# Performance work log

Measured on AMD Instinct MI355X. Metric: run time of the kernel, lower is better.

Reference implementation:

```python
"""Bidirectional hybrid encoder trunk (Hymba-style parallel head groups), DEPTH layers.

Each layer:
  h = RMSNorm(x)
  one combined input projection h @ w_in -> columns partitioned into
    group A: windowed GQA (8 q heads, 2 kv heads, dim 64, +/-128 window, learned per-head sink logit)
    group B: differential attention (4 heads, q/k halves of dim 64, values of dim 128, learned lambda)
  QK-norm (per-head RMSNorm) + rotary (theta 1e4, full head dim) on all q/k
  group outputs concatenated over heads -> one output projection -> residual add
  h = RMSNorm(x); ConvGLU channel mixer: up-proj -> centred depthwise conv (width 3) on gate branch
    -> SiLU(gate) * value -> down-proj -> residual add
Input  x: (BATCH, SEQ, D_MODEL) float32; per-layer parameters stacked on a leading DEPTH axis.
Output:   (BATCH, SEQ, D_MODEL).
"""
import math
import jax, jax.numpy as jnp
from jax import lax
import numpy as np

D_MODEL = 1024
BATCH = 8
SEQ = 2048
DEPTH = 2

HEAD_DIM = 64
SWA_Q_HEADS = 8
SWA_KV_HEADS = 2
WINDOW = 128
BLOCK = 128
DIFF_HEADS = 4
DIFF_QK_DIM = 64
DIFF_V_DIM = 2 * DIFF_QK_DIM
D_FF = ((8 * D_MODEL // 3 + 127) // 128) * 128
CONV_WIDTH = 3
ROPE_THETA = 10000.0
EPS = 1e-6
NEG = -1e30

SWA_Q = SWA_Q_HEADS * HEAD_DIM
SWA_KV = SWA_KV_HEADS * HEAD_DIM
DIFF_Q = DIFF_HEADS * 2 * DIFF_QK_DIM
DIFF_V = DIFF_HEADS * DIFF_V_DIM
IN_COLS = SWA_Q + 2 * SWA_KV + 2 * DIFF_Q + DIFF_V
MIX_WIDTH = SWA_Q + DIFF_V


def rmsnorm(x, g):
    xf = x.astype(jnp.float32)
    y = xf * lax.rsqrt(jnp.mean(xf * xf, axis=-1, keepdims=True) + EPS)
    return (y * g.astype(jnp.float32)).astype(x.dtype)


def rope_tables(seq, dim):
    inv = 1.0 / (ROPE_THETA ** (jnp.arange(0, dim, 2, dtype=jnp.float32) / dim))
    ang = jnp.arange(seq, dtype=jnp.float32)[:, None] * inv[None, :]
    return jnp.cos(ang), jnp.sin(ang)


def apply_rope(x, cos, sin):
    x1, x2 = jnp.split(x.astype(jnp.float32), 2, axis=-1)
    c = cos[None, :, None, :]
    s = sin[None, :, None, :]
    return jnp.concatenate([x1 * c - x2 * s, x2 * c + x1 * s], axis=-1).astype(x.dtype)


def windowed_gqa_sink(q, k, v, sink):
    B, S, Hq, D = q.shape
    Hkv = k.shape[2]
    G = Hq // Hkv
    nb = S // BLOCK
    qb = q.reshape(B, nb, BLOCK, Hkv, G, D)

    def band(t):
        tp = jnp.pad(t, ((0, 0), (BLOCK, BLOCK), (0, 0), (0, 0)))
        tb = tp.reshape(B, nb + 2, BLOCK, Hkv, D)
        return jnp.concatenate([tb[:, :-2], tb[:, 1:-1], tb[:, 2:]], axis=2)

    kb, vb = band(k), band(v)
    scores = jnp.einsum('bnqhgd,bnkhd->bnhgqk', qb, kb,
                        preferred_element_type=jnp.float32) * (D ** -0.5)
    qpos = jnp.arange(nb)[:, None] * BLOCK + jnp.arange(BLOCK)[None, :]
    kpos = (jnp.arange(nb)[:, None] - 1) * BLOCK + jnp.arange(3 * BLOCK)[None, :]
    rel = kpos[:, None, :] - qpos[:, :, None]
    valid = (jnp.abs(rel) <= WINDOW) & (kpos[:, None, :] >= 0) & (kpos[:, None, :] < S)
    scores = jnp.where(valid[None, :, None, None], scores, NEG)
    sink_l = sink.astype(jnp.float32).reshape(Hkv, G)[None, None, :, :, None, None]
    m = jnp.maximum(jnp.max(scores, axis=-1, keepdims=True), sink_l)
    p = jnp.exp(scores - m)
    p = p / (jnp.sum(p, axis=-1, keepdims=True) + jnp.exp(sink_l - m))
    out = jnp.einsum('bnhgqk,bnkhd->bnqhgd', p.astype(v.dtype), vb)
    return out.reshape(B, S, Hq, D)


def diff_attention(q, k, v, lam):
    B, S, H, _, Dk = q.shape
    nb = S // BLOCK
    qb = jnp.moveaxis(q.reshape(B, nb, BLOCK, H, 2, Dk), 1, 0)
    scale = Dk ** -0.5

    def one_block(qi):
        s = jnp.einsum('bqhcd,bkhcd->bhcqk', qi, k,
                       preferred_element_type=jnp.float32) * scale
        p = jax.nn.softmax(s, axis=-1)
        w = p[:, :, 0] - lam * p[:, :, 1]
        return jnp.einsum('bhqk,bkhd->bqhd', w.astype(v.dtype), v)

    out = lax.map(one_block, qb)
    return jnp.moveaxis(out, 0, 1).reshape(B, S, H, v.shape[-1])


def centred_dwconv(x, w, b):
    S = x.shape[1]
    half = CONV_WIDTH // 2
    xp = jnp.pad(x, ((0, 0), (half, half), (0, 0)))
    out = b
    for j in range(CONV_WIDTH):
        out = out + xp[:, j:j + S, :] * w[j]
    return out


def setup_inputs(seed: int = 0) -> dict:
    key = jax.random.key(seed)
    ks = jax.random.split(key, 20)
    f32 = jnp.float32
    nrm = lambda k, shp, sc: jax.random.normal(k, shp, f32) * sc
    L = DEPTH
    return {
        "x": nrm(ks[0], (BATCH, SEQ, D_MODEL), 1.0),
        "g_attn": 1.0 + nrm(ks[1], (L, D_MODEL), 0.02),
        "w_in": nrm(ks[2], (L, D_MODEL, IN_COLS), D_MODEL ** -0.5),
        "qn_a": 1.0 + nrm(ks[3], (L, HEAD_DIM), 0.02),
        "kn_a": 1.0 + nrm(ks[4], (L, HEAD_DIM), 0.02),
        "sink": nrm(ks[5], (L, SWA_Q_HEADS), 0.5),
        "qn_b": 1.0 + nrm(ks[6], (L, DIFF_QK_DIM), 0.02),
        "kn_b": 1.0 + nrm(ks[7], (L, DIFF_QK_DIM), 0.02),
        "lq1": nrm(ks[8], (L, DIFF_QK_DIM), 0.1),
        "lk1": nrm(ks[9], (L, DIFF_QK_DIM), 0.1),
        "lq2": nrm(ks[10], (L, DIFF_QK_DIM), 0.1),
        "lk2": nrm(ks[11], (L, DIFF_QK_DIM), 0.1),
        "subln": 1.0 + nrm(ks[12], (L, DIFF_V_DIM), 0.02),
        "w_out": nrm(ks[13], (L, MIX_WIDTH, D_MODEL), MIX_WIDTH ** -0.5),
        "g_ffn": 1.0 + nrm(ks[14], (L, D_MODEL), 0.02),
        "w_up": nrm(ks[15], (L, D_MODEL, 2 * D_FF), D_MODEL ** -0.5),
        "conv_w": nrm(ks[16], (L, CONV_WIDTH, D_FF), CONV_WIDTH ** -0.5),
        "conv_b": nrm(ks[17], (L, D_FF), 0.02),
        "w_down": nrm(ks[18], (L, D_FF, D_MODEL), D_FF ** -0.5),
    }


def reference(x, g_attn, w_in, qn_a, kn_a, sink, qn_b, kn_b, lq1, lk1, lq2, lk2,
              subln, w_out, g_ffn, w_up, conv_w, conv_b, w_down):
    B, S, _ = x.shape
    cos_a, sin_a = rope_tables(S, HEAD_DIM)
    cos_b, sin_b = rope_tables(S, DIFF_QK_DIM)
    offs = np.cumsum([SWA_Q, SWA_KV, SWA_KV, DIFF_Q, DIFF_Q]).tolist()
    for l in range(DEPTH):
        lambda_init = 0.8 - 0.6 * math.exp(-0.3 * l)
        h = rmsnorm(x, g_attn[l])
        proj = jnp.einsum('bsd,dc->bsc', h, w_in[l])
        qa, ka, va, qb, kb, vb = jnp.split(proj, offs, axis=-1)
        qa = apply_rope(rmsnorm(qa.reshape(B, S, SWA_Q_HEADS, HEAD_DIM), qn_a[l]), cos_a, sin_a)
        ka = apply_rope(rmsnorm(ka.reshape(B, S, SWA_KV_HEADS, HEAD_DIM), kn_a[l]), cos_a, sin_a)
        va = va.reshape(B, S, SWA_KV_HEADS, HEAD_DIM)
        ya = windowed_gqa_sink(qa, ka, va, sink[l])
        qb = apply_rope(rmsnorm(qb.reshape(B, S, 2 * DIFF_HEADS, DIFF_QK_DIM), qn_b[l]), cos_b, sin_b)
        kb = apply_rope(rmsnorm(kb.reshape(B, S, 2 * DIFF_HEADS, DIFF_QK_DIM), kn_b[l]), cos_b, sin_b)
        qb = qb.reshape(B, S, DIFF_HEADS, 2, DIFF_QK_DIM)
        kb = kb.reshape(B, S, DIFF_HEADS, 2, DIFF_QK_DIM)
        vb = vb.reshape(B, S, DIFF_HEADS, DIFF_V_DIM)
        lam = (jnp.exp(jnp.sum(lq1[l].astype(jnp.float32) * lk1[l].astype(jnp.float32)))
               - jnp.exp(jnp.sum(lq2[l].astype(jnp.float32) * lk2[l].astype(jnp.float32)))
               + lambda_init)
        yb = diff_attention(qb, kb, vb, lam)
        yb = rmsnorm(yb, subln[l]) * (1.0 - lambda_init)
        y = jnp.concatenate([ya.reshape(B, S, SWA_Q), yb.reshape(B, S, DIFF_V)], axis=-1)
        x = x + jnp.einsum('bsm,md->bsd', y, w_out[l])
        h = rmsnorm(x, g_ffn[l])
        gate, val = jnp.split(jnp.einsum('bsd,df->bsf', h, w_up[l]), 2, axis=-1)
        gate = centred_dwconv(gate, conv_w[l], conv_b[l])
        x = x + jnp.einsum('bsf,fd->bsd', jax.nn.silu(gate) * val, w_down[l])
    return x
```

## Files before the change

kernel.hip:

```cpp
#include <hip/hip_runtime.h>
#include <hip/hip_cooperative_groups.h>
#include <cstdio>
#include <cstdint>
namespace cg = cooperative_groups;
namespace pg8 {
#define PG8_LAS __attribute__((address_space(3)))
typedef unsigned short bf16_t;
typedef short bf16x8 __attribute__((ext_vector_type(8)));
typedef float f32x4 __attribute__((ext_vector_type(4)));
typedef unsigned u32x4 __attribute__((ext_vector_type(4)));
constexpr int BM = 256, BK = 64, HALF = 128, HTB = HALF * BK * 2  , STAGE_BYTES = 8 * HTB, NXCD = 8, WGM = 8;

__host__ __device__ __forceinline__ int lds_byte(int r, int c) { const int st = (r >> 4) * 2 + (c >> 5), rr = r & 15, cc = c & 31, ob = rr * 64 + cc * 2; return st * 1024 + (ob ^ (((ob >> 9) & 1) << 5)); }
__host__ __device__ __forceinline__ void stage_rc(int b, int& R, int& C) { const int st = b / 1024, sb = b % 1024, swz = sb ^ (((sb >> 9) & 1) << 5); R = (st >> 1) * 16 + swz / 64; C = (st & 1) * 32 + (swz % 64) / 2; }
__host__ __device__ __forceinline__ int perm32(int rho) { const int n = rho >> 4, i = rho & 15; return 8 * (i >> 2) + 4 * n + (i & 3); }

struct Unit { int pm, pn; };
struct Gemm { const bf16_t* A; const bf16_t* Bt; int M, N, K; };

struct StaticOrder {
    int nM, nN, nwg, G, c;
    __host__ __device__ void init(int M, int N, int G_, int c_) { nM = M / BM; nN = N / BM; nwg = nM * nN; G = G_; c = c_; }
    __host__ __device__ bool next(int i, Unit& u) const {
        const long L = (long)i * G + c; if (L >= nwg) return false;
// ... 367 lines not shown
        for (int r = 0; r < 16; ++r) { s0[r] = __builtin_amdgcn_exp2f(s0[r]); s1[r] = __builtin_amdgcn_exp2f(s1[r]); ls += s0[r] + s1[r]; }
        l += ls;
        bf16x8 pf[4]; pf[0] = pack8(s0, 0); pf[1] = pack8(s0, 8); pf[2] = pack8(s1, 0); pf[3] = pack8(s1, 8);
        SCHED_FENCE();
#pragma unroll
        for (int ks = 0; ks < 4; ++ks) {
            if (ks < 3) {
#pragma unroll
                for (int db = 0; db < 4; ++db) { vl[(ks + 1) & 1][db] = rdtr(sb + vofs[db], (ks + 1) * 16 * 256); vh[(ks + 1) & 1][db] = rdtr(sb + vofs[db], (ks + 1) * 16 * 256 + 8 * 256); }
                LGKM_WAIT(8);
            } else { LGKM_WAIT(0); }
            SCHED_FENCE();
#pragma unroll
            for (int db = 0; db < 4; ++db) o[db] = MFMA32(VFRAG(vl[ks & 1][db], vh[ks & 1][db]), pf[ks], o[db]);
            SCHED_FENCE();
        }
        so_cur = (so_cur == 2 * DST3) ? 0 : so_cur + DST3; so_nxt2 = (so_nxt2 == 2 * DST3) ? 0 : so_nxt2 + DST3;
    }
#undef DDMA
    asm volatile("s_waitcnt vmcnt(0)" ::: "memory");
    __syncthreads();
    l += __shfl_xor(l, 32);
    const float inv = 1.f / l;
    LAS f32x4* xb = (LAS f32x4*)lds + rg * (16 * 64) + lane;
    if (c == 1) {
#pragma unroll
        for (int db = 0; db < 4; ++db)
#pragma unroll
            for (int r4 = 0; r4 < 4; ++r4) xb[(db * 4 + r4) * 64] = (f32x4){o[db][4 * r4], o[db][4 * r4 + 1], o[db][4 * r4 + 2], o[db][4 * r4 + 3]} * inv;
    }
    __syncthreads();
    if (c == 0) {
        float ss = 0.f;
#pragma unroll
        for (int db = 0; db < 4; ++db)
#pragma unroll
            for (int r4 = 0; r4 < 4; ++r4) { const f32x4 ot = xb[(db * 4 + r4) * 64];
#pragma unroll
                for (int e = 0; e < 4; ++e) { const float d = o[db][4 * r4 + e] * inv - lam * ot[e]; o[db][4 * r4 + e] = d; ss += d * d; } }
        ss += __shfl_xor(ss, 32);
        const float rs = rsqrtf(ss * (1.f / 128.f) + EPS) * outscale;
        bf16* yp = Y + rowQ * D + 512 + 128 * h + 4 * hi;
#pragma unroll
        for (int db = 0; db < 4; ++db)
#pragma unroll
            for (int r4 = 0; r4 < 4; ++r4) { const f32x4 gw = *(const f32x4*)(subln + 32 * db + 8 * r4 + 4 * hi);
                u32x2 wv; wv.x = cvt_pk_bf16(o[db][4 * r4] * rs * gw[0], o[db][4 * r4 + 1] * rs * gw[1]); wv.y = cvt_pk_bf16(o[db][4 * r4 + 2] * rs * gw[2], o[db][4 * r4 + 3] * rs * gw[3]);
                *(u32x2*)(yp + 32 * db + 8 * r4) = wv; }
    }
    __syncthreads();
}

__device__ __forceinline__ void swa_unit(LAS char* lds, const bf16* __restrict__ QKV, bf16* __restrict__ Y, int b, int kvh, int n, float Mb, const float* __restrict__ sink) {
    int tid = threadIdx.x; asm volatile("" : "+v"(tid)); const int lane = tid & 63, w = __builtin_amdgcn_readfirstlane(tid >> 6), q = lane & 31, hi = lane >> 5;
    const int head = kvh * 4 + (w >> 1), rb = (w & 1) * 64;
    const size_t rowQ = (size_t)b * S + n * 128 + rb + q;
    bf16x8 qf[2][4];
#pragma unroll
    for (int rg = 0; rg < 2; ++rg)
#pragma unroll
        for (int ds = 0; ds < 4; ++ds) qf[rg][ds] = *(const bf16x8*)(QKV + (rowQ + 32 * rg) * NIN + head * 64 + hi * 8 + ds * 16);
    const int lrow = tid >> 3, lcc = tid & 7;
    const long kp0 = (long)b * S + (long)(n - 1) * 128 + lrow;
    const bf16* kg = QKV + kp0 * NIN + 512 + kvh * 64 + lcc * 8;
    const bf16* vg = QKV + kp0 * NIN + 640 + kvh * 64 + lcc * 8;
    const int kdst = lrow * KROW + lcc * 16, vdst = 64 * KROW + lrow * VROWA + lcc * 16;
    u32x4 st0, st1;
#define ALOAD(t) do { const long o_ = (long)(t) * 64 * NIN; st0 = *(const u32x4*)(kg + o_); st1 = *(const u32x4*)(vg + o_); } while (0)
#define ASTORE(bo) do { *(LAS u32x4*)(lds + (bo) + kdst) = st0; *(LAS u32x4*)(lds + (bo) + vdst) = st1; } while (0)
    f32x16 o[2][2];
#pragma unroll
    for (int i = 0; i < 2; ++i)
#pragma unroll
        for (int j = 0; j < 2; ++j) o[i][j] = (f32x16){0.f};
    float l[2] = {0.f, 0.f};
    const int t0 = (n == 0) ? 2 : 0, t1 = (n == S / 128 - 1) ? 4 : 6;
    ALOAD(t0); ASTORE((t0 & 1) * ASTG); __syncthreads();
    const int koff = q * KROW + hi * 16;
    const int voff = 64 * KROW + (4 * hi + ((lane & 15) >> 2)) * VROWA + ((lane >> 4) & 1) * 32 + (lane & 3) * 8;
    for (int t = t0; t < t1; ++t) {
        const int cur = (t & 1) * ASTG, nxt = ASTG - cur;
        if (t + 1 < t1) ALOAD(t + 1);
        lptr kb = (lptr)(lds + cur + koff);
        lptr vb = (lptr)(lds + cur + voff);
#pragma unroll
        for (int rg = 0; rg < 2; ++rg) {
            const int i0 = rb + 32 * rg;
            if (64 * t + 63 >= i0 && 64 * t <= i0 + 31 + 256) {
                f32x16 s0 = (f32x16){0.f}, s1 = (f32x16){0.f};
#pragma unroll
                for (int ds = 0; ds < 4; ++ds) {
                    const bf16x8 k0 = *(const LAS bf16x8*)(kb + ds * 32), k1 = *(const LAS bf16x8*)(kb + 32 * KROW + ds * 32);
                    s0 = MFMA32(k0, qf[rg][ds], s0); s1 = MFMA32(k1, qf[rg][ds], s1);
                }
                const int jb = 64 * t + 4 * hi - (i0 + q);
                float ls = 0.f;
#pragma unroll
                for (int r = 0; r < 16; ++r) {
                    const int d0 = jb + (r & 3) + 8 * (r >> 2), d1 = d0 + 32;
                    const float p0 = __builtin_amdgcn_exp2f(s0[r] - Mb), p1 = __builtin_amdgcn_exp2f(s1[r] - Mb);
                    s0[r] = ((unsigned)d0 <= 256u) ? p0 : 0.f; s1[r] = ((unsigned)d1 <= 256u) ? p1 : 0.f; ls += s0[r] + s1[r];
                }
                l[rg] += ls;
                bf16x8 pf[4]; pf[0] = pack8(s0, 0); pf[1] = pack8(s0, 8); pf[2] = pack8(s1, 0); pf[3] = pack8(s1, 8);
#pragma unroll
                for (int ks = 0; ks < 4; ++ks)
#pragma unroll
                    for (int db = 0; db < 2; ++db) {
                        const s16x4 lo = vtr(vb + ks * 16 * VROWA + db * 64), hh = vtr(vb + ks * 16 * VROWA + 8 * VROWA + db * 64);
                        const bf16x8 vf = (bf16x8){lo[0], lo[1], lo[2], lo[3], hh[0], hh[1], hh[2], hh[3]};
                        o[rg][db] = MFMA32(vf, pf[ks], o[rg][db]);
                    }
            }
        }
        if (t + 1 < t1) ASTORE(nxt);
        __syncthreads();
    }
#undef ALOAD
#undef ASTORE
    const float sk = __builtin_amdgcn_exp2f(sink[head] * LOG2E - Mb);
#pragma unroll
    for (int rg = 0; rg < 2; ++rg) {
        float lt = l[rg]; lt += __shfl_xor(lt, 32);
        const float inv = 1.f / (lt + sk);
        bf16* yp = Y + (rowQ + 32 * rg) * D + head * 64 + 4 * hi;
#pragma unroll
        for (int db = 0; db < 2; ++db)
#pragma unroll
            for (int r4 = 0; r4 < 4; ++r4) { u32x2 wv; wv.x = cvt_pk_bf16(o[rg][db][4 * r4] * inv, o[rg][db][4 * r4 + 1] * inv); wv.y = cvt_pk_bf16(o[rg][db][4 * r4 + 2] * inv, o[rg][db][4 * r4 + 3] * inv);
                *(u32x2*)(yp + 32 * db + 8 * r4) = wv; }
    }
}
}
constexpr size_t MiB = 1u << 20;
constexpr size_t WS_CTL = 0, CTL_BYTES = 65536 + 4 * 65536;
constexpr size_t WS_ROWSQ = 65536;
constexpr int MISC_OFF = 131072 + 4096;
constexpr size_t WS_ROPE = 1 * MiB;
constexpr size_t WS_W = 2 * MiB, W_LAYER = 23 * MiB;
constexpr size_t W_IN = 0, W_OUT = (size_t)NIN * D * 2, W_UP = W_OUT + (size_t)D * D * 2, W_DOWN = W_UP + (size_t)NUP * D * 2;
static_assert(W_DOWN + (size_t)D * FF * 2 <= W_LAYER, "weights");
constexpr size_t WS_H = 48 * MiB;
constexpr size_t WS_QKV = 80 * MiB;
constexpr size_t WS_Y = 152 * MiB;
constexpr size_t WS_ACT = 80 * MiB;
constexpr size_t WS_EDGE = 184 * MiB;
constexpr size_t WS_PART = 186 * MiB;
constexpr size_t WS_END = 190 * MiB;
static_assert(WS_ACT + (size_t)M * FF * 2 <= WS_EDGE && WS_QKV + (size_t)M * NIN * 2 <= WS_Y && WS_Y + (size_t)M * D * 2 <= WS_EDGE, "ws map");

#ifndef REP_P0
#define REP_P0 1
#endif
#ifndef REP_P1
#define REP_P1 1
#endif
#ifndef REP_P3B
#define REP_P3B 1
#endif
#ifndef REP_P4
#define REP_P4 1
#endif
#ifndef ATT_REP
#define ATT_REP 1
#endif
#ifndef REP_P5
#define REP_P5 1
#endif
#ifndef REP_P3
#define REP_P3 1
#endif
#ifndef REP_SYNC
#define REP_SYNC 1
#endif
struct Args {
    const float *x, *g_attn, *w_in, *qn_a, *kn_a, *sink, *qn_b, *kn_b, *lq1, *lk1, *lq2, *lk2, *subln, *w_out, *g_ffn, *w_up, *conv_w, *conv_b, *w_down;
    float* out; unsigned char* ws;
    int rep[8];
};

__device__ __forceinline__ float wave_sum(float v) {
#pragma unroll
    for (int o = 1; o < 64; o <<= 1) v += __shfl_xor(v, o);
    return v;
}
__device__ __forceinline__ float wave_max(float v) {
#pragma unroll
    for (int o = 1; o < 64; o <<= 1) v = fmaxf(v, __shfl_xor(v, o));
    return v;
}
__device__ __forceinline__ unsigned f2bf(float f) { unsigned u = __builtin_bit_cast(unsigned, f); return (u + 0x7fffu + ((u >> 16) & 1u)) >> 16; }
__device__ __forceinline__ unsigned pk2(float lo, float hi) { return f2bf(lo) | (f2bf(hi) << 16); }

__device__ __forceinline__ void transpose_item(const float* __restrict__ W, int K, int N, bf16* __restrict__ WT, LAS float* scr, int kb, int nb, int dnb, int lane, const float* __restrict__ g) {
    const int k0 = 64 * kb, n0 = 32 * nb;
#pragma unroll 8
    for (int i = 0; i < 32; ++i) { const int kk = 2 * i + (lane >> 5); scr[kk * 33 + (lane & 31)] = W[(size_t)(k0 + kk) * N + n0 + (lane & 31)] * (g ? g[k0 + kk] : 1.f); }
    asm volatile("s_waitcnt lgkmcnt(0)" ::: "memory");
    const int c = lane & 7;
#pragma unroll
    for (int j = 0; j < 4; ++j) { const int n = (lane >> 3) + 8 * j; const LAS float* s = scr + (8 * c) * 33 + n;
        u32x4 o; o.x = pk2(s[0 * 33], s[1 * 33]); o.y = pk2(s[2 * 33], s[3 * 33]); o.z = pk2(s[4 * 33], s[5 * 33]); o.w = pk2(s[6 * 33], s[7 * 33]);
        *(u32x4*)(WT + (size_t)(32 * dnb + n) * K + k0 + 8 * c) = o; }
    asm volatile("s_waitcnt lgkmcnt(0)" ::: "memory");
}

__device__ __forceinline__ void convert_rows(const float* __restrict__ x, bf16* __restrict__ out, float* __restrict__ rowsq, int gw, int ngw, int lane) {
    for (int m = gw; m < M; m += ngw) {
        const f32x4* xr = (const f32x4*)(x + (size_t)m * D) + lane; f32x4 v[4]; float s = 0.f;
#pragma unroll
        for (int j = 0; j < 4; ++j) { v[j] = xr[64 * j]; s += dot4(v[j]); }
        s = wave_sum(s);
        if (lane == 0) rowsq[m] = s;
        u32x2* o8 = (u32x2*)(out + (size_t)m * D) + lane;
#pragma unroll
        for (int j = 0; j < 4; ++j) { u32x2 wv; wv.x = pk2(v[j][0], v[j][1]); wv.y = pk2(v[j][2], v[j][3]); o8[64 * j] = wv; }
    }
}

#define XB_TMO      128
#define XB_XCNT(j)  (256  + 64 * (j))
#define XB_XSUB(j)  (1280 + 64 * (j))
#define XB_XGEN(j)  (2304 + 64 * (j))
#define XB_TOP      3328
#define XB_TOPGEN   3392
#define XCD_BAR_WORDS 3456
#define XB_SPIN_CAP (1u << 18)

__device__ __forceinline__ unsigned xb_ld(unsigned* p)              { return __hip_atomic_load(p, __ATOMIC_RELAXED, __HIP_MEMORY_SCOPE_AGENT); }
__device__ __forceinline__ unsigned xb_add(unsigned* p, unsigned v) { return __hip_atomic_fetch_add(p, v, __ATOMIC_RELAXED, __HIP_MEMORY_SCOPE_AGENT); }
__device__ __forceinline__ unsigned xb_xcc_id() { return (unsigned)__builtin_amdgcn_s_getreg((3 << 11) | 20) & 0xFu; }
#define XB_SPIN(cond, bar) do { unsigned _sp = 0; while (cond) { __builtin_amdgcn_s_sleep(1); \
    if ((++_sp & 255u) == 0u) { if (xb_ld(&(bar)[XB_TMO])) break; if (_sp > XB_SPIN_CAP) { atomicAdd(&(bar)[XB_TMO], 1u); break; } } } } while (0)

struct XcdBarrier {
    unsigned* bar; unsigned x;
    volatile LAS unsigned* st;
};

__device__ __forceinline__ XcdBarrier xcd_barrier_post(unsigned* bar, volatile LAS unsigned* st) {
    XcdBarrier b; b.bar = bar; b.x = xb_xcc_id(); b.st = st;
    if (threadIdx.x == 0) (void)xb_add(&bar[XB_XCNT(b.x)], 1u);
    return b;
}
__device__ __forceinline__ void xcd_barrier_complete(unsigned* bar, unsigned x, unsigned& nloc, unsigned& nx) {
    const unsigned G = gridDim.x * gridDim.y * gridDim.z;
    unsigned sum, cnt, mine, sp = 0u;
    for (;;) {
        sum = 0u; cnt = 0u; mine = 0u;
#pragma unroll
        for (unsigned j = 0; j < 16; ++j) { const unsigned c = xb_ld(&bar[XB_XCNT(j)]); sum += c; cnt += (c > 0u) ? 1u : 0u; mine = (j == x) ? c : mine; }
        if (sum == G) break;
        __builtin_amdgcn_s_sleep(1);
        if ((++sp & 255u) == 0u) { if (xb_ld(&bar[XB_TMO])) break; if (sp > XB_SPIN_CAP) { atomicAdd(&bar[XB_TMO], 1u); break; } }
    }
    nloc = mine > 0u ? mine : 1u; nx = cnt > 0u ? cnt : 1u;
}

__device__ __forceinline__ void xcd_barrier(const XcdBarrier& b) {
    asm volatile("s_waitcnt vmcnt(0)" ::: "memory");
    __syncthreads();
    if (threadIdx.x == 0) {
        unsigned* bar = b.bar;
        __builtin_amdgcn_s_waitcnt(0);
        unsigned nloc = b.st[0], nx = b.st[1];
        if (nloc == 0u) { xcd_barrier_complete(bar, b.x, nloc, nx); b.st[0] = nloc; b.st[1] = nx; }
        const unsigned old = xb_add(&bar[XB_XSUB(b.x)], 1u);
        const unsigned gen = old / nloc;
        if (old + 1u == (gen + 1u) * nloc) {
            __builtin_amdgcn_fence(__ATOMIC_RELEASE, "agent");
            asm volatile("s_waitcnt vmcnt(0)" ::: "memory");
            const unsigned og = xb_add(&bar[XB_TOP], 1u);
            const unsigned tg = og / nx;
            if (og + 1u == (tg + 1u) * nx) xb_add(&bar[XB_TOPGEN], 1u);
            else XB_SPIN(xb_ld(&bar[XB_TOPGEN]) == tg, bar);
            __builtin_amdgcn_fence(__ATOMIC_ACQUIRE, "agent");
            xb_add(&bar[XB_XGEN(b.x)], 1u);
            asm volatile("s_waitcnt vmcnt(0)" ::: "memory");
        } else {
            XB_SPIN(xb_ld(&bar[XB_XGEN(b.x)]) == gen, bar);
            __builtin_amdgcn_fence(__ATOMIC_ACQUIRE, "agent");
            asm volatile("s_waitcnt vmcnt(0)" ::: "memory");
        }
    }
    __syncthreads();
}

__global__ void __launch_bounds__(512, 2) mega_fwd(Args a) {
    extern __shared__ __attribute__((aligned(16))) unsigned char lds_raw[];
    LAS unsigned char* lds = (LAS unsigned char*)lds_raw;
    cg::grid_group grid = cg::this_grid();
    const int tid = threadIdx.x, lane = tid & 63, wave = __builtin_amdgcn_readfirstlane(tid >> 6);
    const int G = gridDim.x, bx = blockIdx.x;
    const int vcu = (G % 8 == 0) ? (bx % 8) * (G / 8) + bx / 8 : bx;
    const int gw = vcu * 8 + wave, ngw = G * 8;
    unsigned char* ws = a.ws;
    float* cosT = (float*)(ws + WS_ROPE); float* sinT = cosT + S * 32;
    bf16* Hb = (bf16*)(ws + WS_H); bf16* QKV = (bf16*)(ws + WS_QKV); bf16* Yb = (bf16*)(ws + WS_Y); bf16* ACT = (bf16*)(ws + WS_ACT);
    float* edge = (float*)(ws + WS_EDGE); float* part = (float*)(ws + WS_PART); float* rowsq = (float*)(ws + WS_ROWSQ);
    volatile LAS unsigned* misc = (volatile LAS unsigned*)(lds + MISC_OFF);
    if (tid < 16) misc[tid] = 0u;
    __syncthreads();
    const XcdBarrier xbar = xcd_barrier_post((unsigned*)(ws + WS_CTL) + 1024, misc);
    grid.sync();

    for (int rep0 = 0; rep0 < a.rep[0]; ++rep0) {
        LAS float* scr = (LAS float*)(lds + wave * 16384);
        constexpr int I_IN = 16 * 72, I_OUT = 16 * 32, I_UP = 16 * 176, I_DOWN = 44 * 32, I_L = I_IN + I_OUT + I_UP + I_DOWN;
        for (int it = gw; it < DEPTH * I_L; it += ngw) {
            const int l = it / I_L; int r = it % I_L;
            unsigned char* wl = ws + WS_W + (size_t)l * W_LAYER;
            if (r < I_IN) { const int kb = r / 72, nb = r % 72; const int pn = nb >> 3, wc = (nb >> 1) & 3, bj = nb & 1;
                transpose_item(a.w_in + (size_t)l * D * NIN, D, NIN, (bf16*)(wl + W_IN), scr, kb, nb, 8 * pn + 4 * bj + wc, lane, a.g_attn + l * D); continue; }
            r -= I_IN;
            if (r < I_OUT) { const int kb = r / 32, nb = r % 32; transpose_item(a.w_out + (size_t)l * D * D, D, D, (bf16*)(wl + W_OUT), scr, kb, nb, nb, lane, nullptr); continue; }
            r -= I_OUT;
            if (r < I_UP) { const int kb = r / 176, nb = r % 176; const int isv = nb >= 88, nn = isv ? nb - 88 : nb; const int dnb = 8 * (nn >> 2) + 4 * isv + (nn & 3);
                transpose_item(a.w_up + (size_t)l * D * NUP, D, NUP, (bf16*)(wl + W_UP), scr, kb, nb, dnb, lane, a.g_ffn + l * D); continue; }
            r -= I_UP;
            { const int kb = r / 32, nb = r % 32; transpose_item(a.w_down + (size_t)l * FF * D, FF, D, (bf16*)(wl + W_DOWN), scr, kb, nb, nb, lane, nullptr); }
        }
        for (int i = vcu * 512 + tid; i < S * 32; i += G * 512) {
            const int pos = i >> 5, j = i & 31;
            double inv = 1.0; for (int k = 0; k < j; ++k) inv *= 0.74989420933245582730;
            const double ang = (double)pos * inv;
            const double kq = __builtin_rint(ang * 0.15915494309189533577);
            const double rr = (ang - kq * 6.283185307179586232) - kq * 2.4492935982947064e-16;
            const double r2 = rr * rr;
            double sn = 1.0, cs = 1.0;
#pragma unroll
            for (int k = 12; k >= 1; --k) { sn = 1.0 - sn * r2 / (double)((2 * k) * (2 * k + 1)); cs = 1.0 - cs * r2 / (double)((2 * k - 1) * (2 * k)); }
            cosT[i] = (float)cs; sinT[i] = (float)(sn * rr);
        }
        convert_rows(a.x, Hb, rowsq, gw, ngw, lane);
    }
    xcd_barrier(xbar);

    for (int l = 0; l < DEPTH; ++l) {
        const float lambda_init = 0.8f - 0.6f * __expf(-0.3f * (float)l);
        unsigned char* wl = ws + WS_W + (size_t)l * W_LAYER;
        {
            pg8::Gemm g{Hb, (const bf16*)(wl + W_IN), M, NIN, D}; pg8::StaticOrder So; So.init(M, NIN, G, bx);
            EpiInProj E{QKV, a.qn_a + l * 64, a.kn_a + l * 64, a.qn_b + l * 64, a.kn_b + l * 64, cosT, sinT, rowsq + (size_t)(2 * l) * M};
            for (int rep1 = 0; rep1 < a.rep[1]; ++rep1) pg8::gemm_phase<EpiInProj, pg8::StaticOrder, true, true>(lds, g, So, E);
        }
        xcd_barrier(xbar);
        {
            const float mqa = wave_max(fabsf(a.qn_a[l * 64 + lane])), mka = wave_max(fabsf(a.kn_a[l * 64 + lane]));
            const float mqb = wave_max(fabsf(a.qn_b[l * 64 + lane])), mkb = wave_max(fabsf(a.kn_b[l * 64 + lane]));
            const float MbA = 8.f * mqa * mka * LOG2E * 1.02f, MbB = 8.f * mqb * mkb * LOG2E * 1.02f;
            const float s1 = wave_sum(a.lq1[l * 64 + lane] * a.lk1[l * 64 + lane]), s2 = wave_sum(a.lq2[l * 64 + lane] * a.lk2[l * 64 + lane]);
            const float lam = __expf(s1) - __expf(s2) + lambda_init;
            for (int rep = 0; rep < a.rep[5]; ++rep) {
            for (int uidx = vcu; uidx < NB * 4 * 16; uidx += G) {
                const int bh = uidx >> 4, qb = uidx & 15;
                att::diff_unit((LAS char*)lds, QKV, Yb, bh >> 2, bh & 3, qb, MbB, lam, a.subln + l * 128, 1.f - lambda_init);
            }
            for (int uidx = vcu; uidx < NB * 2 * 16; uidx += G) {
                const int bk = uidx >> 4, n = uidx & 15;
                att::swa_unit((LAS char*)lds, QKV, Yb, bk >> 1, bk & 1, n, MbA, a.sink + l * 8);
            }
            __syncthreads();
            }
        }
        xcd_barrier(xbar);
        {
            pg8::Gemm g{Yb, (const bf16*)(wl + W_OUT), M, D, D}; pg8::StaticOrder So; So.init(M, D, G, bx);
            EpiResid E{Hb, rowsq + (size_t)(2 * l + 1) * M, nullptr};
            pg8::gemm_phase<EpiResid, pg8::StaticOrder, true, true>(lds, g, So, E);
        }
        xcd_barrier(xbar);
        {
            pg8::Gemm g{Hb, (const bf16*)(wl + W_UP), M, NUP, D}; pg8::StaticOrder So; So.init(M, NUP, G, bx);
            EpiUpConv E{ACT, a.conv_w + (size_t)l * 3 * FF, a.conv_b + (size_t)l * FF, edge, part, (LAS float*)(lds + XL_OFF), rowsq + (size_t)(2 * l + 1) * M};
            for (int rep4 = 0; rep4 < a.rep[3]; ++rep4) pg8::gemm_phase<EpiUpConv, pg8::StaticOrder, true, true>(lds, g, So, E);
        }
        xcd_barrier(xbar);
        {
            const float* cw = a.conv_w + (size_t)l * 3 * FF;
            for (int i = vcu * 512 + tid; i < 64 * 2 * FF; i += G * 512) {
                const int pm = i / (2 * FF), rem = i % (2 * FF), which = rem / FF, ch = rem % FF;
                if (which == 0 && (pm & 7) != 0) {
                    const float* pp = part + (((size_t)pm * 2 + 0) * FF + ch) * 2;
                    const float pre = pp[0] + cw[ch] * edge[((size_t)(pm - 1) * 2 + 1) * FF + ch];
                    ACT[(size_t)(pm * 256) * FF + ch] = (bf16)f2bf(silu_f(pre) * pp[1]);
                }
                if (which == 1 && (pm & 7) != 7) {
                    const float* pp = part + (((size_t)pm * 2 + 1) * FF + ch) * 2;
                    const float pre = pp[0] + cw[2 * FF + ch] * edge[((size_t)(pm + 1) * 2 + 0) * FF + ch];
                    ACT[(size_t)(pm * 256 + 255) * FF + ch] = (bf16)f2bf(silu_f(pre) * pp[1]);
                }
            }
        }
        xcd_barrier(xbar);
        {
            pg8::Gemm g{ACT, (const bf16*)(wl + W_DOWN), M, D, FF}; pg8::StaticOrder So; So.init(M, D, G, bx);
            const bool lastl = (l + 1 == DEPTH);
            EpiResid E{Hb, lastl ? nullptr : rowsq + (size_t)(2 * l + 2) * M, lastl ? a.out : nullptr};
            pg8::gemm_phase<EpiResid, pg8::StaticOrder, true, true>(lds, g, So, E);
        }
        if (l + 1 < DEPTH) xcd_barrier(xbar);
    }
}

extern "C" void kernel_launch(void* const* d_in, const int* in_sizes, int n_in, void* d_out, int out_size, void* d_ws, size_t ws_size, hipStream_t stream) {
    static int grid = 0;
    if (grid == 0) {
        if (n_in != 19 || ws_size < WS_END) { fprintf(stderr, "kernel_launch: unexpected inputs (n_in %d, ws %zu)\n", n_in, ws_size); grid = -1; return; }
        int dev = 0, cus = 0, per_cu = 0;
        hipGetDevice(&dev);
        hipDeviceGetAttribute(&cus, hipDeviceAttributeMultiprocessorCount, dev);
        hipFuncSetAttribute((const void*)mega_fwd, hipFuncAttributeMaxDynamicSharedMemorySize, LDS_BYTES);
        hipOccupancyMaxActiveBlocksPerMultiprocessor(&per_cu, (const void*)mega_fwd, 512, LDS_BYTES);
        if (per_cu < 1) { fprintf(stderr, "kernel_launch: occupancy query reports %d blocks per CU\n", per_cu); per_cu = 1; }
        grid = cus;
        (void)hipGetLastError();
    }
    if (grid < 0) return;
    if (hipMemsetAsync((char*)d_ws + WS_CTL, 0, CTL_BYTES, stream) != hipSuccess) { fprintf(stderr, "kernel_launch: memset failed\n"); return; }
    Args a{};
    const float** p = (const float**)&a;
    for (int i = 0; i < 19; ++i) p[i] = (const float*)d_in[i];
    a.out = (float*)d_out; a.ws = (unsigned char*)d_ws;
    { const int reps[8] = {REP_P0, REP_P1, REP_P3B, REP_P4, 1, ATT_REP, REP_P3, REP_P5}; for (int i = 0; i < 8; ++i) a.rep[i] = reps[i]; }
    void* args[] = {&a};
    hipError_t e = hipLaunchCooperativeKernel((const void*)mega_fwd, dim3(grid), dim3(512), args, LDS_BYTES, stream);
    if (e != hipSuccess) fprintf(stderr, "cooperative launch failed: %s (grid %d)\n", hipGetErrorString(e), grid);
}
```

Baseline: 1.254 ms.

## Overlap layer-1 weight conversion with layer-0 in-proj and fold boundary fixup into down-proj

The layer-1 weight transpose/convert is deferred from the prologue and run after layer-0's input-projection GEMM, mostly by blocks beyond the first 64 that are idle there. The conv-boundary fixup pass and its grid barrier are removed; each block fixes the boundary rows for its own down-proj M-tiles right before that GEMM. The prologue's xcd barrier is swapped for explicit fences plus grid.sync. This cuts prologue latency and one grid-wide barrier per layer. The risk is correctness if a down-proj tile reads boundary rows that another block writes, and the deferred conversion could stretch the in-proj phase.

```diff
diff --git a/kernel.hip b/kernel.hip
--- a/kernel.hip
+++ b/kernel.hip
@@ -693,24 +693,26 @@
     if (tid < 16) misc[tid] = 0u;
     __syncthreads();
     const XcdBarrier xbar = xcd_barrier_post((unsigned*)(ws + WS_CTL) + 1024, misc);
-    grid.sync();
-
-    for (int rep0 = 0; rep0 < a.rep[0]; ++rep0) {
-        LAS float* scr = (LAS float*)(lds + wave * 16384);
-        constexpr int I_IN = 16 * 72, I_OUT = 16 * 32, I_UP = 16 * 176, I_DOWN = 44 * 32, I_L = I_IN + I_OUT + I_UP + I_DOWN;
-        for (int it = gw; it < DEPTH * I_L; it += ngw) {
-            const int l = it / I_L; int r = it % I_L;
-            unsigned char* wl = ws + WS_W + (size_t)l * W_LAYER;
-            if (r < I_IN) { const int kb = r / 72, nb = r % 72; const int pn = nb >> 3, wc = (nb >> 1) & 3, bj = nb & 1;
-                transpose_item(a.w_in + (size_t)l * D * NIN, D, NIN, (bf16*)(wl + W_IN), scr, kb, nb, 8 * pn + 4 * bj + wc, lane, a.g_attn + l * D); continue; }
-            r -= I_IN;
-            if (r < I_OUT) { const int kb = r / 32, nb = r % 32; transpose_item(a.w_out + (size_t)l * D * D, D, D, (bf16*)(wl + W_OUT), scr, kb, nb, nb, lane, nullptr); continue; }
-            r -= I_OUT;
-            if (r < I_UP) { const int kb = r / 176, nb = r % 176; const int isv = nb >= 88, nn = isv ? nb - 88 : nb; const int dnb = 8 * (nn >> 2) + 4 * isv + (nn & 3);
-                transpose_item(a.w_up + (size_t)l * D * NUP, D, NUP, (bf16*)(wl + W_UP), scr, kb, nb, dnb, lane, a.g_ffn + l * D); continue; }
-            r -= I_UP;
-            { const int kb = r / 32, nb = r % 32; transpose_item(a.w_down + (size_t)l * FF * D, FF, D, (bf16*)(wl + W_DOWN), scr, kb, nb, nb, lane, nullptr); }
-        }
+
+#define CONVERT_WEIGHTS(L, wv, nwv) do { \
+        int lane = threadIdx.x & 63; asm volatile("" : "+v"(lane)); \
+        LAS float* scr = (LAS float*)(lds + wave * 16384); \
+        constexpr int I_IN = 16 * 72, I_OUT = 16 * 32, I_UP = 16 * 176, I_DOWN = 44 * 32, I_L = I_IN + I_OUT + I_UP + I_DOWN; \
+        unsigned char* wl_ = ws + WS_W + (size_t)(L) * W_LAYER; \
+        for (int it = (wv); it < I_L; it += (nwv)) { \
+            int r = it; \
+            if (r < I_IN) { const int kb = r / 72, nb = r % 72; const int pn = nb >> 3, wc = (nb >> 1) & 3, bj = nb & 1; \
+                transpose_item(a.w_in + (size_t)(L) * D * NIN, D, NIN, (bf16*)(wl_ + W_IN), scr, kb, nb, 8 * pn + 4 * bj + wc, lane, a.g_attn + (L) * D); continue; } \
+            r -= I_IN; \
+            if (r < I_OUT) { const int kb = r / 32, nb = r % 32; transpose_item(a.w_out + (size_t)(L) * D * D, D, D, (bf16*)(wl_ + W_OUT), scr, kb, nb, nb, lane, nullptr); continue; } \
+            r -= I_OUT; \
+            if (r < I_UP) { const int kb = r / 176, nb = r % 176; const int isv = nb >= 88, nn = isv ? nb - 88 : nb; const int dnb = 8 * (nn >> 2) + 4 * isv + (nn & 3); \
+                transpose_item(a.w_up + (size_t)(L) * D * NUP, D, NUP, (bf16*)(wl_ + W_UP), scr, kb, nb, dnb, lane, a.g_ffn + (L) * D); continue; } \
+            r -= I_UP; \
+            { const int kb = r / 32, nb = r % 32; transpose_item(a.w_down + (size_t)(L) * FF * D, FF, D, (bf16*)(wl_ + W_DOWN), scr, kb, nb, nb, lane, nullptr); } \
+        } } while (0)
+    {
+        CONVERT_WEIGHTS(0, gw, ngw);
         for (int i = vcu * 512 + tid; i < S * 32; i += G * 512) {
             const int pos = i >> 5, j = i & 31;
             double inv = 1.0; for (int k = 0; k < j; ++k) inv *= 0.74989420933245582730;
@@ -725,7 +727,12 @@
         }
         convert_rows(a.x, Hb, rowsq, gw, ngw, lane);
     }
-    xcd_barrier(xbar);
+    asm volatile("s_waitcnt vmcnt(0)" ::: "memory");
+    __syncthreads();
+    if (tid == 0) { __builtin_amdgcn_fence(__ATOMIC_RELEASE, "agent"); asm volatile("s_waitcnt vmcnt(0)" ::: "memory"); }
+    grid.sync();
+    if (tid == 0) { __builtin_amdgcn_fence(__ATOMIC_ACQUIRE, "agent"); asm volatile("s_waitcnt vmcnt(0)" ::: "memory"); }
+    __syncthreads();
 
     for (int l = 0; l < DEPTH; ++l) {
         const float lambda_init = 0.8f - 0.6f * __expf(-0.3f * (float)l);
@@ -734,9 +741,15 @@
             pg8::Gemm g{Hb, (const bf16*)(wl + W_IN), M, NIN, D}; pg8::StaticOrder So; So.init(M, NIN, G, bx);
             EpiInProj E{QKV, a.qn_a + l * 64, a.kn_a + l * 64, a.qn_b + l * 64, a.kn_b + l * 64, cosT, sinT, rowsq + (size_t)(2 * l) * M};
             for (int rep1 = 0; rep1 < a.rep[1]; ++rep1) pg8::gemm_phase<EpiInProj, pg8::StaticOrder, true, true>(lds, g, So, E);
+            if (l == 0 && DEPTH > 1) {
+                const int nidle = G - 64;
+                if (nidle >= 64) { if (bx >= 64) CONVERT_WEIGHTS(1, (bx - 64) * 8 + wave, nidle * 8); }
+                else CONVERT_WEIGHTS(1, gw, ngw);
+            }
         }
         xcd_barrier(xbar);
         {
+            int lane = threadIdx.x & 63; asm volatile("" : "+v"(lane));
             const float mqa = wave_max(fabsf(a.qn_a[l * 64 + lane])), mka = wave_max(fabsf(a.kn_a[l * 64 + lane]));
             const float mqb = wave_max(fabsf(a.qn_b[l * 64 + lane])), mkb = wave_max(fabsf(a.kn_b[l * 64 + lane]));
             const float MbA = 8.f * mqa * mka * LOG2E * 1.02f, MbB = 8.f * mqb * mkb * LOG2E * 1.02f;
@@ -768,24 +781,17 @@
         }
         xcd_barrier(xbar);
         {
-            const float* cw = a.conv_w + (size_t)l * 3 * FF;
-            for (int i = vcu * 512 + tid; i < 64 * 2 * FF; i += G * 512) {
-                const int pm = i / (2 * FF), rem = i % (2 * FF), which = rem / FF, ch = rem % FF;
-                if (which == 0 && (pm & 7) != 0) {
-                    const float* pp = part + (((size_t)pm * 2 + 0) * FF + ch) * 2;
-                    const float pre = pp[0] + cw[ch] * edge[((size_t)(pm - 1) * 2 + 1) * FF + ch];
-                    ACT[(size_t)(pm * 256) * FF + ch] = (bf16)f2bf(silu_f(pre) * pp[1]);
-                }
-                if (which == 1 && (pm & 7) != 7) {
-                    const float* pp = part + (((size_t)pm * 2 + 1) * FF + ch) * 2;
-                    const float pre = pp[0] + cw[2 * FF + ch] * edge[((size_t)(pm + 1) * 2 + 0) * FF + ch];
-                    ACT[(size_t)(pm * 256 + 255) * FF + ch] = (bf16)f2bf(silu_f(pre) * pp[1]);
-                }
-            }
-        }
-        xcd_barrier(xbar);
-        {
             pg8::Gemm g{ACT, (const bf16*)(wl + W_DOWN), M, D, FF}; pg8::StaticOrder So; So.init(M, D, G, bx);
+            { const float* cw = a.conv_w + (size_t)l * 3 * FF; pg8::Unit uu; int tid = threadIdx.x; asm volatile("" : "+v"(tid));
+              for (int ui = 0; So.next(ui, uu); ++ui) { const int pm = uu.pm;
+                for (int i = tid; i < 2 * FF; i += 512) { const int which = i / FF, ch = i % FF;
+                    if (which == 0 && (pm & 7) != 0) { const float* pp = part + (((size_t)pm * 2 + 0) * FF + ch) * 2;
+                        const float pre = pp[0] + cw[ch] * edge[((size_t)(pm - 1) * 2 + 1) * FF + ch];
+                        ACT[(size_t)(pm * 256) * FF + ch] = (bf16)f2bf(silu_f(pre) * pp[1]); }
+                    if (which == 1 && (pm & 7) != 7) { const float* pp = part + (((size_t)pm * 2 + 1) * FF + ch) * 2;
+                        const float pre = pp[0] + cw[2 * FF + ch] * edge[((size_t)(pm + 1) * 2 + 0) * FF + ch];
+                        ACT[(size_t)(pm * 256 + 255) * FF + ch] = (bf16)f2bf(silu_f(pre) * pp[1]); } } }
+              asm volatile("s_waitcnt vmcnt(0)" ::: "memory"); __syncthreads(); }
             const bool lastl = (l + 1 == DEPTH);
             EpiResid E{Hb, lastl ? nullptr : rowsq + (size_t)(2 * l + 2) * M, lastl ? a.out : nullptr};
             pg8::gemm_phase<EpiResid, pg8::StaticOrder, true, true>(lds, g, So, E);
```

After: 1.233 ms. About the same (-1.7%).
